# Kernel tuning notes

Measured on AMD Instinct MI355X. Metric: run time of the kernel, lower is better.

The kernel has to match this reference:

```python
import math
import jax
import jax.numpy as jnp
from jax import lax
import numpy as np

D_MODEL = 1024
BATCH = 8
SEQ = 2048
DEPTH = 2
DEC_BATCH = 16
DEC_SEQ = 4096

HEAD_DIM = 64
GRID_W = 64
NA_HEADS = 8
NA_WIN_ROWS = 8
NA_WIN_COLS = 16
NA_QCOLS = 16
NA_KCOLS = 32
GQA_Q_HEADS = 8
GQA_KV_HEADS = 2
AXIAL_THETA = 10000.0
DIFF_HEADS = 8
D_FF = 4 * D_MODEL
ROPE_THETA = 10000.0
Q_BLOCK = 128
NORM_EPS = 1e-6
QK_NORM_EPS = 1e-6
SUBLN_EPS = 1e-5

A_WIDTH = NA_HEADS * HEAD_DIM
B_Q_WIDTH = GQA_Q_HEADS * HEAD_DIM
B_KV_WIDTH = GQA_KV_HEADS * HEAD_DIM
EVEN_IN = 3 * A_WIDTH + B_Q_WIDTH + 2 * B_KV_WIDTH
EVEN_OUT = A_WIDTH + B_Q_WIDTH
EVEN_SPLITS = [A_WIDTH, 2 * A_WIDTH, 3 * A_WIDTH, 3 * A_WIDTH + B_Q_WIDTH,
               3 * A_WIDTH + B_Q_WIDTH + B_KV_WIDTH]
DIFF_WIDTH = 2 * DIFF_HEADS * HEAD_DIM
ODD_IN = 3 * DIFF_WIDTH
ODD_SPLITS = [DIFF_WIDTH, 2 * DIFF_WIDTH]
N_EVEN = (DEPTH + 1) // 2
N_ODD = DEPTH // 2


def rmsnorm(x, g, eps=NORM_EPS):
    xf = x.astype(jnp.float32)
    y = xf * lax.rsqrt(jnp.mean(xf * xf, axis=-1, keepdims=True) + eps)
    return (y * g.astype(jnp.float32)).astype(x.dtype)


def rope_angles(pos, dim, theta):
    inv_freq = 1.0 / jnp.power(theta, jnp.arange(0, dim, 2, dtype=jnp.float32) / dim)
    ang = pos.astype(jnp.float32)[:, None] * inv_freq[None, :]
    return jnp.cos(ang), jnp.sin(ang)


def apply_rope(x, cos, sin):
    xf = x.astype(jnp.float32)
    half = xf.shape[-1] // 2
    x1, x2 = xf[..., :half], xf[..., half:]
    c = cos[None, :, None, :]
    s = sin[None, :, None, :]
    return jnp.concatenate([x1 * c - x2 * s, x2 * c + x1 * s], axis=-1).astype(x.dtype)


def apply_axial_rope(x, T):
    t = jnp.arange(T)
    half = x.shape[-1] // 2
    cr, sr = rope_angles(t // GRID_W, half, AXIAL_THETA)
    cc, sc = rope_angles(t % GRID_W, half, AXIAL_THETA)
    return jnp.concatenate([apply_rope(x[..., :half], cr, sr),
                            apply_rope(x[..., half:], cc, sc)], axis=-1)


def split_heads(z, n_heads, head_dim):
    B, T, _ = z.shape
    return z.reshape(B, T, n_heads, head_dim)


def neighbourhood_attention(q, k, v, rpb):
    B, T, H, dh = q.shape
    rows = T // GRID_W
    kr = min(NA_WIN_ROWS, rows)
    n_cb = GRID_W // NA_QCOLS
    qc = np.arange(GRID_W).reshape(n_cb, NA_QCOLS)
    band0 = np.clip(qc[:, 0] - NA_WIN_COLS // 2, 0, GRID_W - NA_KCOLS)
    kc = band0[:, None] + np.arange(NA_KCOLS)
    win0 = np.clip(qc - NA_WIN_COLS // 2, 0, GRID_W - NA_WIN_COLS)
    kcb = kc[:, None, :]
    col_mask = (kcb >= win0[..., None]) & (kcb < win0[..., None] + NA_WIN_COLS)
    dcol = np.clip(kcb - qc[..., None] + (NA_WIN_COLS - 1), 0, 2 * NA_WIN_COLS - 2)
    rpb_col = rpb[:, :, dcol]
    mask6 = jnp.asarray(col_mask)[None, None, :, :, None, :]
    qg = q.reshape(B, rows, GRID_W, H, dh)
    kg = k.reshape(B, rows, GRID_W, H, dh)
    vg = v.reshape(B, rows, GRID_W, H, dh)
    scale = dh ** -0.5

    def one_row(r):
        r0 = jnp.clip(r - kr // 2, 0, rows - kr)
        q_r = lax.dynamic_index_in_dim(qg, r, axis=1, keepdims=False).reshape(B, n_cb, NA_QCOLS, H, dh)
        k_r = lax.dynamic_slice_in_dim(kg, r0, kr, axis=1)[:, :, kc]
        v_r = lax.dynamic_slice_in_dim(vg, r0, kr, axis=1)[:, :, kc]
        s = jnp.einsum('bnqhd,brnkhd->bhnqrk', q_r, k_r).astype(jnp.float32) * scale
        drow = r0 + jnp.arange(kr) - r + (NA_WIN_ROWS - 1)
        bias = jnp.take(rpb_col, drow, axis=1).transpose(0, 2, 3, 1, 4)
        s = jnp.where(mask6, s + bias[None].astype(jnp.float32), -jnp.inf)
        p = jax.nn.softmax(s.reshape(B, H, n_cb, NA_QCOLS, kr * NA_KCOLS), axis=-1)
        p = p.reshape(B, H, n_cb, NA_QCOLS, kr, NA_KCOLS).astype(v.dtype)
        o = jnp.einsum('bhnqrk,brnkhd->bnqhd', p, v_r)
        return o.reshape(B, GRID_W, H, dh)

    out = lax.map(one_row, jnp.arange(rows))
    return out.transpose(1, 0, 2, 3, 4).reshape(B, T, H * dh)


def gqa_attention(q, k, v):
    B, T, Hq, dh = q.shape
    Hkv = k.shape[2]
    G = Hq // Hkv
    nblk = T // Q_BLOCK
    scale = dh ** -0.5
    qb = q.reshape(B, nblk, Q_BLOCK, Hkv, G, dh).transpose(1, 0, 2, 3, 4, 5)

    def one_block(q_blk):
        s = jnp.einsum('bqhgd,bkhd->bhgqk', q_blk, k).astype(jnp.float32) * scale
        p = jax.nn.softmax(s, axis=-1).astype(v.dtype)
        return jnp.einsum('bhgqk,bkhd->bqhgd', p, v)

    out = lax.map(one_block, qb)
    return out.transpose(1, 0, 2, 3, 4, 5).reshape(B, T, Hq * dh)


def diff_attention(q, k, v, lam):
    B, T, H2, dh = q.shape
    H = H2 // 2
    nblk = T // Q_BLOCK
    scale = dh ** -0.5
    qb = q.reshape(B, nblk, Q_BLOCK, H, 2, dh).transpose(1, 0, 2, 3, 4, 5)
    kk = k.reshape(B, T, H, 2, dh)

    def one_block(q_blk):
        s = jnp.einsum('bqhcd,bkhcd->bhcqk', q_blk, kk).astype(jnp.float32) * scale
        p = jax.nn.softmax(s, axis=-1)
        a = (p[:, :, 0] - lam * p[:, :, 1]).astype(v.dtype)
        return jnp.einsum('bhqk,bkhe->bqhe', a, v)

    out = lax.map(one_block, qb)
    return out.transpose(1, 0, 2, 3, 4).reshape(B, T, H, 2 * dh)


def encoder_trunk(x, ln_mix_e, w_in_e, rpb, q_norm_b, k_norm_b, w_out_e,
                  ln_mix_o, w_in_o, lambda_q1, lambda_k1, lambda_q2, lambda_k2, subln_g, w_out_o,
                  ln_mlp, w_up, w_down, ln_f):
    B, T, _ = x.shape
    cos1, sin1 = rope_angles(jnp.arange(T), HEAD_DIM, ROPE_THETA)
    for layer in range(DEPTH):
        j = layer // 2
        if layer % 2 == 0:
            h = rmsnorm(x, ln_mix_e[j])
            proj = h @ w_in_e[j]
            qa, ka, va, qb, kb, vb = jnp.split(proj, EVEN_SPLITS, axis=-1)
            a_out = neighbourhood_attention(split_heads(qa, NA_HEADS, HEAD_DIM),
                                            split_heads(ka, NA_HEADS, HEAD_DIM),
                                            split_heads(va, NA_HEADS, HEAD_DIM), rpb[j])
            qb = apply_axial_rope(rmsnorm(split_heads(qb, GQA_Q_HEADS, HEAD_DIM), q_norm_b[j], QK_NORM_EPS), T)
            kb = apply_axial_rope(rmsnorm(split_heads(kb, GQA_KV_HEADS, HEAD_DIM), k_norm_b[j], QK_NORM_EPS), T)
            b_out = gqa_attention(qb, kb, split_heads(vb, GQA_KV_HEADS, HEAD_DIM))
            x = x + jnp.concatenate([a_out, b_out], axis=-1) @ w_out_e[j]
        else:
            h = rmsnorm(x, ln_mix_o[j])
            proj = h @ w_in_o[j]
            qc, kc, vc = jnp.split(proj, ODD_SPLITS, axis=-1)
            qc = apply_rope(split_heads(qc, 2 * DIFF_HEADS, HEAD_DIM), cos1, sin1)
            kc = apply_rope(split_heads(kc, 2 * DIFF_HEADS, HEAD_DIM), cos1, sin1)
            vc = split_heads(vc, DIFF_HEADS, 2 * HEAD_DIM)
            lam_init = 0.8 - 0.6 * math.exp(-0.3 * layer)
            lam = (jnp.exp(jnp.sum(lambda_q1[j].astype(jnp.float32) * lambda_k1[j].astype(jnp.float32)))
                   - jnp.exp(jnp.sum(lambda_q2[j].astype(jnp.float32) * lambda_k2[j].astype(jnp.float32)))
                   + lam_init)
            o = diff_attention(qc, kc, vc, lam)
            o = rmsnorm(o, subln_g[j], SUBLN_EPS) * (1.0 - lam_init)
            x = x + o.reshape(B, T, DIFF_WIDTH) @ w_out_o[j]
        h = rmsnorm(x, ln_mlp[layer])
        x = x + jnp.square(jax.nn.relu(h @ w_up[layer])) @ w_down[layer]
    return rmsnorm(x, ln_f)


def setup_inputs(seed: int = 0) -> dict:
    key = jax.random.key(seed)
    ks = jax.random.split(key, 24)
    f32 = jnp.float32

    def normal(k, shape, scale):
        return jax.random.normal(k, shape, dtype=f32) * scale

    def gain(k, shape):
        return 1.0 + 0.02 * jax.random.normal(k, shape, dtype=f32)

    return {
        "x_prompt": normal(ks[0], (BATCH, SEQ, D_MODEL), 1.0),
        "x_sample": normal(ks[1], (DEC_BATCH, DEC_SEQ, D_MODEL), 1.0),
        "ln_mix_e": gain(ks[2], (N_EVEN, D_MODEL)),
        "w_in_e": normal(ks[3], (N_EVEN, D_MODEL, EVEN_IN), D_MODEL ** -0.5),
        "rpb": normal(ks[4], (N_EVEN, NA_HEADS, 2 * NA_WIN_ROWS - 1, 2 * NA_WIN_COLS - 1), 0.02),
        "q_norm_b": gain(ks[5], (N_EVEN, HEAD_DIM)),
        "k_norm_b": gain(ks[6], (N_EVEN, HEAD_DIM)),
        "w_out_e": normal(ks[7], (N_EVEN, EVEN_OUT, D_MODEL), EVEN_OUT ** -0.5),
        "ln_mix_o": gain(ks[8], (N_ODD, D_MODEL)),
        "w_in_o": normal(ks[9], (N_ODD, D_MODEL, ODD_IN), D_MODEL ** -0.5),
        "lambda_q1": normal(ks[10], (N_ODD, HEAD_DIM), 0.1),
        "lambda_k1": normal(ks[11], (N_ODD, HEAD_DIM), 0.1),
        "lambda_q2": normal(ks[12], (N_ODD, HEAD_DIM), 0.1),
        "lambda_k2": normal(ks[13], (N_ODD, HEAD_DIM), 0.1),
        "subln_g": gain(ks[14], (N_ODD, 2 * HEAD_DIM)),
        "w_out_o": normal(ks[15], (N_ODD, DIFF_WIDTH, D_MODEL), DIFF_WIDTH ** -0.5),
        "ln_mlp": gain(ks[16], (DEPTH, D_MODEL)),
        "w_up": normal(ks[17], (DEPTH, D_MODEL, D_FF), D_MODEL ** -0.5),
        "w_down": normal(ks[18], (DEPTH, D_FF, D_MODEL), D_FF ** -0.5),
        "ln_f": gain(ks[19], (D_MODEL,)),
    }


def reference(x_prompt, x_sample, ln_mix_e, w_in_e, rpb, q_norm_b, k_norm_b, w_out_e,
              ln_mix_o, w_in_o, lambda_q1, lambda_k1, lambda_q2, lambda_k2, subln_g, w_out_o,
              ln_mlp, w_up, w_down, ln_f):
    y_prompt = encoder_trunk(x_prompt, ln_mix_e, w_in_e, rpb, q_norm_b, k_norm_b, w_out_e,
                             ln_mix_o, w_in_o, lambda_q1, lambda_k1, lambda_q2, lambda_k2, subln_g, w_out_o,
                             ln_mlp, w_up, w_down, ln_f)
    y_sample = encoder_trunk(x_sample, ln_mix_e, w_in_e, rpb, q_norm_b, k_norm_b, w_out_e,
                             ln_mix_o, w_in_o, lambda_q1, lambda_k1, lambda_q2, lambda_k2, subln_g, w_out_o,
                             ln_mlp, w_up, w_down, ln_f)
    return (y_prompt, y_sample)
```

## Files before the change

kernel.hip:

```cpp
#include <hip/hip_runtime.h>
#include <hip/hip_cooperative_groups.h>
#include <cstdio>
#include <cstdint>
namespace cg = cooperative_groups;
namespace pg8 {
#define PG8_LAS __attribute__((address_space(3)))
typedef unsigned short bf16_t;
typedef short bf16x8 __attribute__((ext_vector_type(8)));
typedef float f32x4 __attribute__((ext_vector_type(4)));
typedef unsigned u32x4 __attribute__((ext_vector_type(4)));
constexpr int BM = 256, BK = 64, HALF = 128, HTB = HALF * BK * 2  , STAGE_BYTES = 8 * HTB, NXCD = 8, WGM = 8;

__host__ __device__ __forceinline__ int lds_byte(int r, int c) { const int st = (r >> 4) * 2 + (c >> 5), rr = r & 15, cc = c & 31, ob = rr * 64 + cc * 2; return st * 1024 + (ob ^ (((ob >> 9) & 1) << 5)); }
__host__ __device__ __forceinline__ void stage_rc(int b, int& R, int& C) { const int st = b / 1024, sb = b % 1024, swz = sb ^ (((sb >> 9) & 1) << 5); R = (st >> 1) * 16 + swz / 64; C = (st & 1) * 32 + (swz % 64) / 2; }
__host__ __device__ __forceinline__ int perm32(int rho) { const int n = rho >> 4, i = rho & 15; return 8 * (i >> 2) + 4 * n + (i & 3); }

struct Unit { int pm, pn; };
struct Gemm { const bf16_t* A; const bf16_t* Bt; int M, N, K; };

struct StaticOrder {
    int nM, nN, nwg, G, c;
    __host__ __device__ void init(int M, int N, int G_, int c_) { nM = M / BM; nN = N / BM; nwg = nM * nN; G = G_; c = c_; }
    __host__ __device__ bool next(int i, Unit& u) const {
        const long L = (long)i * G + c; if (L >= nwg) return false;
// ... 455 lines not shown
#pragma unroll
        for (int i = 0; i < 16; ++i) mx = max3f(mx, s0[i], s1[i]);
        mx *= sc;
    }
    mx = fmaxf(mx, __shfl_xor(mx, 32));
    const float m_new = fmaxf(m_run, mx);
    if (__any(m_new > m_run)) {
        const float alpha = __builtin_amdgcn_exp2f(m_run - m_new);
        l_run *= alpha;
#pragma unroll
        for (int db = 0; db < NDB; ++db)
#pragma unroll
            for (int i = 0; i < 16; ++i) o[db][i] *= alpha;
        m_run = m_new;
    }
    float rs = 0.f;
    if (NA) {
#pragma unroll
        for (int i = 0; i < 16; ++i) { s0[i] = __builtin_amdgcn_exp2f(s0[i] - m_new); s1[i] = __builtin_amdgcn_exp2f(s1[i] - m_new); rs += s0[i] + s1[i]; }
    } else {
#pragma unroll
        for (int i = 0; i < 16; ++i) { s0[i] = __builtin_amdgcn_exp2f(fmaf(s0[i], sc, -m_new)); s1[i] = __builtin_amdgcn_exp2f(fmaf(s1[i], sc, -m_new)); rs += s0[i] + s1[i]; }
    }
    l_run += rs;
    bf16x8 pa[4];
    {
        u32x4 w;
        w.x = pk2(s0[0], s0[1]); w.y = pk2(s0[2], s0[3]); w.z = pk2(s0[4], s0[5]); w.w = pk2(s0[6], s0[7]); pa[0] = __builtin_bit_cast(bf16x8, w);
        w.x = pk2(s0[8], s0[9]); w.y = pk2(s0[10], s0[11]); w.z = pk2(s0[12], s0[13]); w.w = pk2(s0[14], s0[15]); pa[1] = __builtin_bit_cast(bf16x8, w);
        w.x = pk2(s1[0], s1[1]); w.y = pk2(s1[2], s1[3]); w.z = pk2(s1[4], s1[5]); w.w = pk2(s1[6], s1[7]); pa[2] = __builtin_bit_cast(bf16x8, w);
        w.x = pk2(s1[8], s1[9]); w.y = pk2(s1[10], s1[11]); w.z = pk2(s1[12], s1[13]); w.w = pk2(s1[14], s1[15]); pa[3] = __builtin_bit_cast(bf16x8, w);
    }
    if (NDB == 2) {
#pragma unroll
        for (int s = 0; s < 4; ++s) {
            o[0] = MFMA32(__builtin_shufflevector(vlo[0][s], vhh[0][s], 0, 1, 2, 3, 4, 5, 6, 7), pa[s], o[0]);
            o[1] = MFMA32(__builtin_shufflevector(vlo[NPRE - 1][s], vhh[NPRE - 1][s], 0, 1, 2, 3, 4, 5, 6, 7), pa[s], o[1]);
        }
    } else {
        s16x4 clo[4], chh[4];
#pragma unroll
        for (int s = 0; s < 4; ++s) { clo[s] = vtr(Vb + s * 1024); chh[s] = vtr(Vb + s * 1024 + 512); }
#pragma unroll
        for (int db = 0; db < NDB; ++db) {
            s16x4 nlo[4], nhh[4];
            if (db + 1 < NDB) {
#pragma unroll
                for (int s = 0; s < 4; ++s) { nlo[s] = vtr(Vb + (db + 1) * 4096 + s * 1024); nhh[s] = vtr(Vb + (db + 1) * 4096 + s * 1024 + 512); }
            }
#pragma unroll
            for (int s = 0; s < 4; ++s) o[db] = MFMA32(__builtin_shufflevector(clo[s], chh[s], 0, 1, 2, 3, 4, 5, 6, 7), pa[s], o[db]);
            if (db + 1 < NDB) {
#pragma unroll
                for (int s = 0; s < 4; ++s) { clo[s] = nlo[s]; chh[s] = nhh[s]; }
            }
        }
    }
}

template <int DV, bool NA>
__device__ __forceinline__ void flash_pass(char* lds, const bf16_t* Qw, const bf16_t* Kh, const bf16_t* Vh, int pitch,
                                           int tb, int te, int wb, int we, float sc, int na_qc0, int na_r, f32x16 (&o)[DV / 32], float& l_tot) {
    constexpr int NVL = DV / 64, NDB = DV / 32;
    int tid_ = threadIdx.x; asm volatile("" : "+v"(tid_));
    const int tid = tid_, lane = tid & 63, r32 = lane & 31, hi = lane >> 5;
    bf16x8 qf[4];
#pragma unroll
    for (int d0 = 0; d0 < 4; ++d0) qf[d0] = *(const bf16x8*)(Qw + (size_t)r32 * pitch + d0 * 16 + hi * 8);
    float m_run = -1e30f, l_run = 0.f;
#pragma unroll
    for (int db = 0; db < NDB; ++db)
#pragma unroll
        for (int i = 0; i < 16; ++i) o[db][i] = 0.f;
    const int krow = tid >> 3, kch = tid & 7;
    const int kdst = krow * 128 + ((kch ^ ((krow >> 1) & 7)) << 4);
    const bf16_t* ksrc = Kh + (size_t)krow * pitch + kch * 8;
    int vdst[NVL]; const bf16_t* vsrc[NVL];
#pragma unroll
    for (int i = 0; i < NVL; ++i) {
        const int vrow = (NVL == 1) ? (tid >> 3) : ((tid >> 4) + 32 * i), vch = (NVL == 1) ? (tid & 7) : (tid & 15), d = vch * 8;
        vdst[i] = ((d >> 5) * 8 + (vrow >> 3)) * 512 + (vrow & 7) * 64 + (d & 31) * 2;
        vsrc[i] = Vh + (size_t)vrow * pitch + d;
    }
    const size_t tstride = (size_t)64 * pitch;
    u32x4 kA, vA[NVL], kB, vB[NVL];
#define FP_LOAD(K_, V_, tt) do { K_ = *(const u32x4*)(ksrc + (size_t)(tt) * tstride); _Pragma("unroll") for (int i_ = 0; i_ < NVL; ++i_) V_[i_] = *(const u32x4*)(vsrc[i_] + (size_t)(tt) * tstride); } while (0)
#define FP_WRITE(K_, V_, bb) do { *(u32x4*)(lds + A_KOFF + (bb) * 8192 + kdst) = K_; _Pragma("unroll") for (int i_ = 0; i_ < NVL; ++i_) *(u32x4*)(lds + A_VOFF + (bb) * 16384 + vdst[i_]) = V_[i_]; } while (0)
    FP_LOAD(kA, vA, tb);
    FP_WRITE(kA, vA, 0);
    if (tb + 1 < te) FP_LOAD(kA, vA, tb + 1);
    __syncthreads();
    const int koff = r32 * 128;
    const int vlane = (4 * hi + ((lane & 15) >> 2)) * 64 + ((lane >> 4) & 1) * 32 + (lane & 3) * 8;
    for (int t = tb; t < te; t += 2) {
        if (t + 2 < te) FP_LOAD(kB, vB, t + 2);
        if (t >= wb && t < we) tile_compute<DV, NA>(lds, 0, t, qf, koff, vlane, r32, hi, sc, na_qc0, na_r, o, m_run, l_run);
        if (t + 1 < te) FP_WRITE(kA, vA, 1);
        __syncthreads();
        if (t + 1 >= te) break;
        if (t + 3 < te) FP_LOAD(kA, vA, t + 3);
        if (t + 1 >= wb && t + 1 < we) tile_compute<DV, NA>(lds, 1, t + 1, qf, koff, vlane, r32, hi, sc, na_qc0, na_r, o, m_run, l_run);
        if (t + 2 < te) FP_WRITE(kB, vB, 0);
        __syncthreads();
    }
#undef FP_LOAD
#undef FP_WRITE
    l_tot = l_run + __shfl_xor(l_run, 32);
}

#define VTR_ASM(dst, addr, off) asm volatile("ds_read_b64_tr_b16 %0, %1 offset:%2" : "=&v"(dst) : "v"(addr), "i"(off) : "memory")
#define VSET_WAIT(L, H) asm volatile("s_waitcnt lgkmcnt(0)" : "+v"(L[0]), "+v"(L[1]), "+v"(L[2]), "+v"(L[3]), "+v"(H[0]), "+v"(H[1]), "+v"(H[2]), "+v"(H[3]) :: "memory")
template <int DV, int KOFFB, int VOFFB>
__device__ __forceinline__ void dense_step(char* lds, const bf16x8 (&qf)[4], int koff, int vlane, int r32, int hi, float sc,
                                           f32x16& s0, f32x16& s1, f32x16 (&o)[DV / 32], float& m_run, float& l_run) {
    constexpr int NDB = DV / 32;
    const char* Kb = lds + KOFFB;
    const LAS char* Vb = (const LAS char*)(lds + VOFFB + vlane);
    const unsigned vaddr = (unsigned)(uintptr_t)(lds + vlane);
    constexpr int VO = VOFFB;
    bf16x8 kf0[4], kf1[4];
#pragma unroll
    for (int d0 = 0; d0 < 4; ++d0) {
        const int off = koff + (((2 * d0 + hi) ^ ((r32 >> 1) & 7)) << 4);
        kf0[d0] = *(const bf16x8*)(Kb + off);
        kf1[d0] = *(const bf16x8*)(Kb + 4096 + off);
    }
    s16x4 vlo[2][4], vhh[2][4];
    if (NDB == 2) {
#pragma unroll
        for (int g = 0; g < 2; ++g)
#pragma unroll
            for (int s = 0; s < 4; ++s) { vlo[g][s] = vtr(Vb + g * 4096 + s * 1024); vhh[g][s] = vtr(Vb + g * 4096 + s * 1024 + 512); }
    }
    asm volatile("s_nop 15\n\ts_nop 7" : "+v"(s0), "+v"(s1));
    float mx = -1e30f, mxb = -1e30f;
#pragma unroll
    for (int i = 0; i < 16; i += 2) { mx = max3f(mx, s0[i], s1[i]); mxb = max3f(mxb, s0[i + 1], s1[i + 1]); }
    mx = fmaxf(mx, mxb) * sc;
    mx = fmaxf(mx, __shfl_xor(mx, 32));
    const float m_new = fmaxf(m_run, mx);
    if (__any(m_new > m_run)) {
        const float alpha = __builtin_amdgcn_exp2f(m_run - m_new);
        l_run *= alpha;
#pragma unroll
        for (int db = 0; db < NDB; ++db)
#pragma unroll
            for (int i = 0; i < 16; ++i) o[db][i] *= alpha;
        m_run = m_new;
    }
    s16x4 alo[4], ahh[4], blo[4], bhh[4];
    if (NDB == 4) {
        VTR_ASM(alo[0], vaddr, VO + 0 * 4096); VTR_ASM(ahh[0], vaddr, VO + 0 * 4096 + 512); VTR_ASM(alo[1], vaddr, VO + 1 * 4096); VTR_ASM(ahh[1], vaddr, VO + 1 * 4096 + 512);
        VTR_ASM(alo[2], vaddr, VO + 2 * 4096); VTR_ASM(ahh[2], vaddr, VO + 2 * 4096 + 512); VTR_ASM(alo[3], vaddr, VO + 3 * 4096); VTR_ASM(ahh[3], vaddr, VO + 3 * 4096 + 512);
    }
    f32x16 n0, n1;
#pragma unroll
    for (int i = 0; i < 16; ++i) { n0[i] = 0.f; n1[i] = 0.f; }
#pragma unroll
    for (int d0 = 0; d0 < 4; ++d0) { n0 = MFMA32(kf0[d0], qf[d0], n0); n1 = MFMA32(kf1[d0], qf[d0], n1); }
    float rs = 0.f;
#pragma unroll
    for (int i = 0; i < 16; ++i) { s0[i] = __builtin_amdgcn_exp2f(fmaf(s0[i], sc, -m_new)); s1[i] = __builtin_amdgcn_exp2f(fmaf(s1[i], sc, -m_new)); rs += s0[i] + s1[i]; }
    l_run += rs;
    bf16x8 pa[4];
    {
        u32x4 w;
        w.x = pk2(s0[0], s0[1]); w.y = pk2(s0[2], s0[3]); w.z = pk2(s0[4], s0[5]); w.w = pk2(s0[6], s0[7]); pa[0] = __builtin_bit_cast(bf16x8, w);
        w.x = pk2(s0[8], s0[9]); w.y = pk2(s0[10], s0[11]); w.z = pk2(s0[12], s0[13]); w.w = pk2(s0[14], s0[15]); pa[1] = __builtin_bit_cast(bf16x8, w);
        w.x = pk2(s1[0], s1[1]); w.y = pk2(s1[2], s1[3]); w.z = pk2(s1[4], s1[5]); w.w = pk2(s1[6], s1[7]); pa[2] = __builtin_bit_cast(bf16x8, w);
        w.x = pk2(s1[8], s1[9]); w.y = pk2(s1[10], s1[11]); w.z = pk2(s1[12], s1[13]); w.w = pk2(s1[14], s1[15]); pa[3] = __builtin_bit_cast(bf16x8, w);
    }
    if (NDB == 2) {
#pragma unroll
        for (int s = 0; s < 4; ++s) {
            o[0] = MFMA32(__builtin_shufflevector(vlo[0][s], vhh[0][s], 0, 1, 2, 3, 4, 5, 6, 7), pa[s], o[0]);
            o[1] = MFMA32(__builtin_shufflevector(vlo[1][s], vhh[1][s], 0, 1, 2, 3, 4, 5, 6, 7), pa[s], o[1]);
        }
        s0 = n0; s1 = n1;
#pragma unroll
        for (int i = 0; i < 16; ++i) { __builtin_amdgcn_sched_group_barrier(0x008, 1, 0); __builtin_amdgcn_sched_group_barrier(0x002, 6, 0); }
    } else {
#pragma unroll
        for (int i = 0; i < 8; ++i) { __builtin_amdgcn_sched_group_barrier(0x008, 1, 0); __builtin_amdgcn_sched_group_barrier(0x002, 12, 0); }
        __builtin_amdgcn_sched_barrier(0);
#define PV4(L, H, S_) do { _Pragma("unroll") for (int db_ = 0; db_ < 4; ++db_) o[db_] = MFMA32(__builtin_shufflevector(L[db_], H[db_], 0, 1, 2, 3, 4, 5, 6, 7), pa[S_], o[db_]); } while (0)
#define VRD4(L, H, S_) do { VTR_ASM(L[0], vaddr, VO + 0 * 4096 + (S_) * 1024); VTR_ASM(H[0], vaddr, VO + 0 * 4096 + (S_) * 1024 + 512); VTR_ASM(L[1], vaddr, VO + 1 * 4096 + (S_) * 1024); VTR_ASM(H[1], vaddr, VO + 1 * 4096 + (S_) * 1024 + 512); \
                             VTR_ASM(L[2], vaddr, VO + 2 * 4096 + (S_) * 1024); VTR_ASM(H[2], vaddr, VO + 2 * 4096 + (S_) * 1024 + 512); VTR_ASM(L[3], vaddr, VO + 3 * 4096 + (S_) * 1024); VTR_ASM(H[3], vaddr, VO + 3 * 4096 + (S_) * 1024 + 512); } while (0)
        VSET_WAIT(alo, ahh); VRD4(blo, bhh, 1); __builtin_amdgcn_sched_barrier(0);
        PV4(alo, ahh, 0); __builtin_amdgcn_sched_barrier(0);
        VSET_WAIT(blo, bhh); VRD4(alo, ahh, 2); __builtin_amdgcn_sched_barrier(0);
        PV4(blo, bhh, 1); __builtin_amdgcn_sched_barrier(0);
        VSET_WAIT(alo, ahh); VRD4(blo, bhh, 3); __builtin_amdgcn_sched_barrier(0);
        PV4(alo, ahh, 2); __builtin_amdgcn_sched_barrier(0);
        VSET_WAIT(blo, bhh); __builtin_amdgcn_sched_barrier(0);
        PV4(blo, bhh, 3);
#undef PV4
#undef VRD4
        s0 = n0; s1 = n1;
    }
}

template <int DV>
__device__ __forceinline__ void flash_pass_dense(char* lds, const bf16_t* Qw, const bf16_t* Kh, const bf16_t* Vh, int pitch, int NT, float sc,
                                                 f32x16 (&o)[DV / 32], float& l_tot) {
    constexpr int NVL = DV / 64, NDB = DV / 32;
    int tid_ = threadIdx.x; asm volatile("" : "+v"(tid_));
    const int tid = tid_, lane = tid & 63, r32 = lane & 31, hi = lane >> 5;
    if (__builtin_amdgcn_readfirstlane(tid >> 6) >= 4) __builtin_amdgcn_s_setprio(1);
    bf16x8 qf[4];
#pragma unroll
    for (int d0 = 0; d0 < 4; ++d0) qf[d0] = *(const bf16x8*)(Qw + (size_t)r32 * pitch + d0 * 16 + hi * 8);
    float m_run = -1e30f, l_run = 0.f;
#pragma unroll
    for (int db = 0; db < NDB; ++db)
#pragma unroll
        for (int i = 0; i < 16; ++i) o[db][i] = 0.f;
    const int krow = tid >> 3, kch = tid & 7;
    const int kdst = krow * 128 + ((kch ^ ((krow >> 1) & 7)) << 4);
    const bf16_t* ksrc = Kh + (size_t)krow * pitch + kch * 8;
    int vdst[NVL]; const bf16_t* vsrc[NVL];
#pragma unroll
    for (int i = 0; i < NVL; ++i) {
        const int vrow = (NVL == 1) ? (tid >> 3) : ((tid >> 4) + 32 * i), vch = (NVL == 1) ? (tid & 7) : (tid & 15), d = vch * 8;
        vdst[i] = ((d >> 5) * 8 + (vrow >> 3)) * 512 + (vrow & 7) * 64 + (d & 31) * 2;
        vsrc[i] = Vh + (size_t)vrow * pitch + d;
    }
    const size_t tstride = (size_t)64 * pitch;
    const int last = NT - 1;
    u32x4 kA, vA[NVL], kB, vB[NVL];
#define FD_LOADK(K_, tt) do { K_ = *(const u32x4*)(ksrc + (size_t)min((tt), last) * tstride); } while (0)
#define FD_LOADV(V_, tt) do { _Pragma("unroll") for (int i_ = 0; i_ < NVL; ++i_) V_[i_] = *(const u32x4*)(vsrc[i_] + (size_t)min((tt), last) * tstride); } while (0)
#define FD_WRITEK(K_, bb) do { *(u32x4*)(lds + A_KOFF + (bb) * 8192 + kdst) = K_; } while (0)
#define FD_WRITEV(V_, bb) do { _Pragma("unroll") for (int i_ = 0; i_ < NVL; ++i_) *(u32x4*)(lds + A_VOFF + (bb) * 16384 + vdst[i_]) = V_[i_]; } while (0)
    if (NVL == 1) {
        FD_LOADK(kA, 0); FD_LOADV(vA, 0); FD_LOADK(kB, 1); FD_LOADV(vB, 1);
        *(u32x4*)(lds + 0 * 8192 + kdst) = kA; *(u32x4*)(lds + 32768 + 0 * 8192 + vdst[0]) = vA[0];
        *(u32x4*)(lds + 1 * 8192 + kdst) = kB; *(u32x4*)(lds + 32768 + 1 * 8192 + vdst[0]) = vB[0];
        FD_LOADK(kA, 2);
        *(u32x4*)(lds + 2 * 8192 + kdst) = kA;
    } else {
        FD_LOADK(kA, 0); FD_LOADV(vA, 0); FD_LOADK(kB, 1);
        FD_WRITEK(kA, 0); FD_WRITEV(vA, 0); FD_WRITEK(kB, 1);
        FD_LOADK(kA, 2); FD_LOADV(vA, 1);
    }
    __syncthreads();
    const int koff = r32 * 128;
    const int vlane = (4 * hi + ((lane & 15) >> 2)) * 64 + ((lane >> 4) & 1) * 32 + (lane & 3) * 8;
    f32x16 s0, s1;
    {
#pragma unroll
        for (int i = 0; i < 16; ++i) { s0[i] = 0.f; s1[i] = 0.f; }
        const char* Kb = lds + A_KOFF;
#pragma unroll
        for (int d0 = 0; d0 < 4; ++d0) {
            const int off = koff + (((2 * d0 + hi) ^ ((r32 >> 1) & 7)) << 4);
            const bf16x8 k0 = *(const bf16x8*)(Kb + off), k1 = *(const bf16x8*)(Kb + 4096 + off);
            s0 = MFMA32(k0, qf[d0], s0); s1 = MFMA32(k1, qf[d0], s1);
        }
    }
    __syncthreads();
    if (NVL == 1) {
#define FD4_WK(K_, j) do { *(u32x4*)(lds + (j) * 8192 + kdst) = K_; } while (0)
#define FD4_WV(V_, j) do { *(u32x4*)(lds + 32768 + (j) * 8192 + vdst[0]) = V_[0]; } while (0)
    for (int t = 0; t < NT; t += 4) {
        FD_LOADK(kA, t + 3); FD_LOADV(vA, t + 2); FD_LOADK(kB, t + 4); FD_LOADV(vB, t + 3);
        dense_step<DV, 1 * 8192, 32768 + 0 * 8192>(lds, qf, koff, vlane, r32, hi, sc, s0, s1, o, m_run, l_run);
        dense_step<DV, 2 * 8192, 32768 + 1 * 8192>(lds, qf, koff, vlane, r32, hi, sc, s0, s1, o, m_run, l_run);
        FD4_WK(kA, 3); FD4_WV(vA, 2); FD4_WK(kB, 0); FD4_WV(vB, 3);
        __syncthreads();
        FD_LOADK(kA, t + 5); FD_LOADV(vA, t + 4); FD_LOADK(kB, t + 6); FD_LOADV(vB, t + 5);
        dense_step<DV, 3 * 8192, 32768 + 2 * 8192>(lds, qf, koff, vlane, r32, hi, sc, s0, s1, o, m_run, l_run);
        dense_step<DV, 0 * 8192, 32768 + 3 * 8192>(lds, qf, koff, vlane, r32, hi, sc, s0, s1, o, m_run, l_run);
        FD4_WK(kA, 1); FD4_WV(vA, 0); FD4_WK(kB, 2); FD4_WV(vB, 1);
        __syncthreads();
    }
#undef FD4_WK
#undef FD4_WV
    } else {
    for (int t = 0; t < NT; t += 2) {
        dense_step<DV, A_KOFF + 8192, A_VOFF>(lds, qf, koff, vlane, r32, hi, sc, s0, s1, o, m_run, l_run);
        FD_WRITEK(kA, 0); FD_WRITEV(vA, 1);
        FD_LOADK(kA, t + 3); FD_LOADV(vA, t + 2);
        __syncthreads();
        dense_step<DV, A_KOFF, A_VOFF + 16384>(lds, qf, koff, vlane, r32, hi, sc, s0, s1, o, m_run, l_run);
        FD_WRITEK(kA, 1); FD_WRITEV(vA, 0);
        FD_LOADK(kA, t + 4); FD_LOADV(vA, t + 3);
        __syncthreads();
    }
    }
#undef FD_LOADK
#undef FD_LOADV
#undef FD_WRITEK
#undef FD_WRITEV
    __builtin_amdgcn_s_setprio(0);
    l_tot = l_run + __shfl_xor(l_run, 32);
}

__device__ __forceinline__ void store_o64(const f32x16 (&o)[2], float inv, bf16_t* orow  , int hi) {
#pragma unroll
    for (int db = 0; db < 2; ++db)
#pragma unroll
        for (int g = 0; g < 4; ++g) {
            u32x2 w; w.x = pk2(o[db][4 * g] * inv, o[db][4 * g + 1] * inv); w.y = pk2(o[db][4 * g + 2] * inv, o[db][4 * g + 3] * inv);
            *(u32x2*)(orow + 32 * db + 8 * g + 4 * hi) = w;
        }
}

__device__ __forceinline__ void seq_of_unit(int v, int& b, int& h, int& qb, int& T, int& rowbase) {
    if (v < 2048) { qb = v & 15; h = (v >> 4) & 7; b = v >> 7; T = 4096; rowbase = MP + b * 4096; }
    else { const int x = v - 2048; qb = x & 7; h = (x >> 3) & 7; b = x >> 6; T = 2048; rowbase = b * 2048; }
}

#define XB_TMO      128
#define XB_XCNT(j)  (256  + 64 * (j))
#define XB_XSUB(j)  (1280 + 64 * (j))
#define XB_XGEN(j)  (2304 + 64 * (j))
#define XB_TOP      3328
#define XB_TOPGEN   3392
#define XCD_BAR_WORDS 3456
#define XB_SPIN_CAP (1u << 18)

__device__ __forceinline__ unsigned xb_ld(unsigned* p)              { return __hip_atomic_load(p, __ATOMIC_RELAXED, __HIP_MEMORY_SCOPE_AGENT); }
__device__ __forceinline__ unsigned xb_add(unsigned* p, unsigned v) { return __hip_atomic_fetch_add(p, v, __ATOMIC_RELAXED, __HIP_MEMORY_SCOPE_AGENT); }
__device__ __forceinline__ unsigned xb_xcc_id() { return (unsigned)__builtin_amdgcn_s_getreg((3 << 11) | 20) & 0xFu; }
#define XB_SPIN(cond, bar) do { unsigned _sp = 0; while (cond) { __builtin_amdgcn_s_sleep(1); \
    if ((++_sp & 255u) == 0u) { if (xb_ld(&(bar)[XB_TMO])) break; if (_sp > XB_SPIN_CAP) { atomicAdd(&(bar)[XB_TMO], 1u); break; } } } } while (0)

struct XcdBarrier {
    unsigned* bar; unsigned x;
    volatile LAS unsigned* st;
};

__device__ __forceinline__ XcdBarrier xcd_barrier_post(unsigned* bar, volatile LAS unsigned* st) {
    XcdBarrier b; b.bar = bar; b.x = xb_xcc_id(); b.st = st;
    if (threadIdx.x == 0) (void)xb_add(&bar[XB_XCNT(b.x)], 1u);
    return b;
}
__device__ __forceinline__ void xcd_barrier_complete(unsigned* bar, unsigned x, unsigned& nloc, unsigned& nx) {
    const unsigned G = gridDim.x * gridDim.y * gridDim.z;
    unsigned sum, cnt, mine, sp = 0u;
    for (;;) {
        sum = 0u; cnt = 0u; mine = 0u;
#pragma unroll
        for (unsigned j = 0; j < 16; ++j) { const unsigned c = xb_ld(&bar[XB_XCNT(j)]); sum += c; cnt += (c > 0u) ? 1u : 0u; mine = (j == x) ? c : mine; }
        if (sum == G) break;
        __builtin_amdgcn_s_sleep(1);
        if ((++sp & 255u) == 0u) { if (xb_ld(&bar[XB_TMO])) break; if (sp > XB_SPIN_CAP) { atomicAdd(&bar[XB_TMO], 1u); break; } }
    }
    nloc = mine > 0u ? mine : 1u; nx = cnt > 0u ? cnt : 1u;
}

__device__ __forceinline__ void xcd_barrier(const XcdBarrier& b) {
    asm volatile("s_waitcnt vmcnt(0)" ::: "memory");
    __syncthreads();
    if (threadIdx.x == 0) {
        unsigned* bar = b.bar;
        __builtin_amdgcn_s_waitcnt(0);
        unsigned nloc = b.st[0], nx = b.st[1];
        if (nloc == 0u) { xcd_barrier_complete(bar, b.x, nloc, nx); b.st[0] = nloc; b.st[1] = nx; }
        const unsigned old = xb_add(&bar[XB_XSUB(b.x)], 1u);
        const unsigned gen = old / nloc;
        if (old + 1u == (gen + 1u) * nloc) {
            __builtin_amdgcn_fence(__ATOMIC_RELEASE, "agent");
            asm volatile("s_waitcnt vmcnt(0)" ::: "memory");
            const unsigned og = xb_add(&bar[XB_TOP], 1u);
            const unsigned tg = og / nx;
            if (og + 1u == (tg + 1u) * nx) xb_add(&bar[XB_TOPGEN], 1u);
            else XB_SPIN(xb_ld(&bar[XB_TOPGEN]) == tg, bar);
            __builtin_amdgcn_fence(__ATOMIC_ACQUIRE, "agent");
            xb_add(&bar[XB_XGEN(b.x)], 1u);
            asm volatile("s_waitcnt vmcnt(0)" ::: "memory");
        } else {
            XB_SPIN(xb_ld(&bar[XB_XGEN(b.x)]) == gen, bar);
            __builtin_amdgcn_fence(__ATOMIC_ACQUIRE, "agent");
            asm volatile("s_waitcnt vmcnt(0)" ::: "memory");
        }
    }
    __syncthreads();
}

struct Ctx {
    Params P; char* lds; int tid, lane, wave, G, bid, gw, NGW, vcu;
    float* X; bf16_t *Hb, *PROJ, *ATT, *HID, *WinE, *WoutE, *WinO, *WoutO, *Wup, *Wdn; float *ropeC, *ropeS, *axC, *axS, *rss;
};
__device__ __forceinline__ void ctx_init(Ctx& C, const Params& P, char* lds) {
    C.P = P; C.lds = lds; C.tid = threadIdx.x; C.lane = C.tid & 63; C.wave = __builtin_amdgcn_readfirstlane(C.tid >> 6);
    C.G = gridDim.x; C.bid = blockIdx.x; C.vcu = (C.G % 8 == 0) ? (C.bid % 8) * (C.G / 8) + C.bid / 8 : C.bid; C.gw = C.bid * NWAVES + C.wave; C.NGW = C.G * NWAVES;
    unsigned char* ws = P.ws; C.X = P.out;
    C.Hb = (bf16_t*)(ws + WS_H); C.PROJ = (bf16_t*)(ws + WS_PROJ); C.ATT = (bf16_t*)(ws + WS_ATT); C.HID = (bf16_t*)(ws + WS_HID);
    C.WinE = (bf16_t*)(ws + WS_WINE); C.WoutE = (bf16_t*)(ws + WS_WOUTE); C.WinO = (bf16_t*)(ws + WS_WINO); C.WoutO = (bf16_t*)(ws + WS_WOUTO);
    C.Wup = (bf16_t*)(ws + WS_WUP); C.Wdn = (bf16_t*)(ws + WS_WDN);
    C.ropeC = (float*)(ws + WS_ROPE_C); C.ropeS = (float*)(ws + WS_ROPE_S); C.axC = (float*)(ws + WS_AX_C); C.axS = (float*)(ws + WS_AX_S); C.rss = (float*)(ws + WS_RSS);
}

__device__ __forceinline__ void ph_prologue(const Ctx& C) {
    const Params& P = C.P; const int lane = C.lane;
    float* scr = (float*)(C.lds + C.wave * 16384);
    constexpr int I_INE = 16 * (NE / 32), I_SQ = 16 * 32, I_UP = 16 * (FF / 32), I_DN = 64 * 32;
    constexpr int NITEMS = I_INE + I_SQ + I_UP + I_DN;
    for (int it = C.gw; it < NITEMS; it += C.NGW) {
        int r = it;
        if (r < I_INE) { transpose_item(P.in[3], DM, NE, C.WinE, scr, r, lane, 0, P.in[2]); continue; } r -= I_INE;
        if (r < I_SQ) { transpose_item(P.in[7], DM, DM, C.WoutE, scr, r, lane, -1, nullptr); continue; } r -= I_SQ;
        if (r < I_UP) { transpose_item(P.in[17], DM, FF, C.Wup, scr, r, lane, -1, P.in[16]); continue; } r -= I_UP;
        transpose_item(P.in[18], FF, DM, C.Wdn, scr, r, lane, -1, nullptr);
    }
    for (int idx = C.bid * NTHREADS + C.tid; idx < 4096 * 32; idx += C.G * NTHREADS) {
        const int t = idx >> 5, i = idx & 31;
        const float inv = exp2f(-(float)(2 * i) * (1.f / 64.f) * 13.287712379549449f);
        float c, s; cs_of((float)t * inv, c, s); C.ropeC[idx] = c; C.ropeS[idx] = s;
    }
    for (int idx = C.bid * NTHREADS + C.tid; idx < 64 * 16; idx += C.G * NTHREADS) {
        const int p = idx >> 4, i = idx & 15;
        const float inv = exp2f(-(float)(2 * i) * (1.f / 32.f) * 13.287712379549449f);
        float c, s; cs_of((float)p * inv, c, s); C.axC[idx] = c; C.axS[idx] = s;
    }
    for (int m = C.gw; m < MT; m += 2 * C.NGW) {
        const int m2 = m + C.NGW;
        const float* src = (m < MP) ? P.in[0] + (size_t)m * DM : P.in[1] + (size_t)(m - MP) * DM;
        if (m2 < MT) {
            const float* src2 = (m2 < MP) ? P.in[0] + (size_t)m2 * DM : P.in[1] + (size_t)(m2 - MP) * DM;
            cvt_row_bf16_x2(src, src2, C.Hb + (size_t)m * DM, C.Hb + (size_t)m2 * DM, C.rss + (size_t)m * 16, C.rss + (size_t)m2 * 16, lane);
        } else cvt_row_bf16(src, C.Hb + (size_t)m * DM, C.rss + (size_t)m * 16, lane);
    }
}
__device__ __forceinline__ void ph_weights_late(const Ctx& C, int first) {
    const Params& P = C.P; const int lane = C.lane;
    float* scr = (float*)(C.lds + C.wave * 16384);
    constexpr int I_SQ = 16 * 32, I_INO = 16 * (NO / 32), I_UP = 16 * (FF / 32), I_DN = 64 * 32;
    constexpr int NITEMS = I_INO + I_SQ + I_UP + I_DN;
    const int nw = (C.G - first) * NWAVES;
    for (int it = (C.bid - first) * NWAVES + C.wave; it < NITEMS; it += nw) {
        int r = it;
        if (r < I_INO) { transpose_item(P.in[9], DM, NO, C.WinO, scr, r, lane, 1, P.in[8]); continue; } r -= I_INO;
        if (r < I_SQ) { transpose_item(P.in[15], DM, DM, C.WoutO, scr, r, lane, -1, nullptr); continue; } r -= I_SQ;
        if (r < I_UP) { transpose_item(P.in[17] + (size_t)DM * FF, DM, FF, C.Wup + (size_t)DM * FF, scr, r, lane, -1, P.in[16] + DM); continue; } r -= I_UP;
        transpose_item(P.in[18] + (size_t)DM * FF, FF, DM, C.Wdn + (size_t)DM * FF, scr, r, lane, -1, nullptr);
    }
}
template <class Epi>
__device__ __forceinline__ void ph_gemm(const Ctx& C, const bf16_t* A, const bf16_t* Bt, int N, int K, const Epi& E) {
    pg8::Gemm g{A, Bt, MT, N, K}; pg8::StaticOrder S; S.init(MT, N, C.G, C.bid);
// ... 186 lines not shown
```

Measured before the change: 7.849 ms.

## Stream K/V tiles into LDS with direct global-to-LDS loads in dense flash pass

In the DV=128 dense flash-attention path, the register-staged K/V loads and LDS writes are replaced with global_load_lds transfers issued one step ahead, each followed by a vmcnt(0) wait before the barrier. The V transposed-read schedule in dense_step also now issues the second V sub-tile read up front instead of interleaving it. The aim is to drop register staging and VALU store work and to overlap loads with MFMA compute. In exchange, the full vmcnt wait each half-step may expose load latency, and the per-wave DMA address mapping must match the existing swizzled LDS layout.

Result: no change. 7.776 ms (median of 2 runs) (-0.9%).

```diff
diff --git a/kernel.hip b/kernel.hip
--- a/kernel.hip
+++ b/kernel.hip
@@ -631,6 +631,8 @@
     if (NDB == 4) {
         VTR_ASM(alo[0], vaddr, VO + 0 * 4096); VTR_ASM(ahh[0], vaddr, VO + 0 * 4096 + 512); VTR_ASM(alo[1], vaddr, VO + 1 * 4096); VTR_ASM(ahh[1], vaddr, VO + 1 * 4096 + 512);
         VTR_ASM(alo[2], vaddr, VO + 2 * 4096); VTR_ASM(ahh[2], vaddr, VO + 2 * 4096 + 512); VTR_ASM(alo[3], vaddr, VO + 3 * 4096); VTR_ASM(ahh[3], vaddr, VO + 3 * 4096 + 512);
+        VTR_ASM(blo[0], vaddr, VO + 0 * 4096 + 1024); VTR_ASM(bhh[0], vaddr, VO + 0 * 4096 + 1024 + 512); VTR_ASM(blo[1], vaddr, VO + 1 * 4096 + 1024); VTR_ASM(bhh[1], vaddr, VO + 1 * 4096 + 1024 + 512);
+        VTR_ASM(blo[2], vaddr, VO + 2 * 4096 + 1024); VTR_ASM(bhh[2], vaddr, VO + 2 * 4096 + 1024 + 512); VTR_ASM(blo[3], vaddr, VO + 3 * 4096 + 1024); VTR_ASM(bhh[3], vaddr, VO + 3 * 4096 + 1024 + 512);
     }
     f32x16 n0, n1;
 #pragma unroll
@@ -665,9 +667,9 @@
 #define PV4(L, H, S_) do { _Pragma("unroll") for (int db_ = 0; db_ < 4; ++db_) o[db_] = MFMA32(__builtin_shufflevector(L[db_], H[db_], 0, 1, 2, 3, 4, 5, 6, 7), pa[S_], o[db_]); } while (0)
 #define VRD4(L, H, S_) do { VTR_ASM(L[0], vaddr, VO + 0 * 4096 + (S_) * 1024); VTR_ASM(H[0], vaddr, VO + 0 * 4096 + (S_) * 1024 + 512); VTR_ASM(L[1], vaddr, VO + 1 * 4096 + (S_) * 1024); VTR_ASM(H[1], vaddr, VO + 1 * 4096 + (S_) * 1024 + 512); \
                              VTR_ASM(L[2], vaddr, VO + 2 * 4096 + (S_) * 1024); VTR_ASM(H[2], vaddr, VO + 2 * 4096 + (S_) * 1024 + 512); VTR_ASM(L[3], vaddr, VO + 3 * 4096 + (S_) * 1024); VTR_ASM(H[3], vaddr, VO + 3 * 4096 + (S_) * 1024 + 512); } while (0)
-        VSET_WAIT(alo, ahh); VRD4(blo, bhh, 1); __builtin_amdgcn_sched_barrier(0);
+        VSET_WAIT(alo, ahh); VSET_WAIT(blo, bhh); __builtin_amdgcn_sched_barrier(0);
         PV4(alo, ahh, 0); __builtin_amdgcn_sched_barrier(0);
-        VSET_WAIT(blo, bhh); VRD4(alo, ahh, 2); __builtin_amdgcn_sched_barrier(0);
+        VRD4(alo, ahh, 2); __builtin_amdgcn_sched_barrier(0);
         PV4(blo, bhh, 1); __builtin_amdgcn_sched_barrier(0);
         VSET_WAIT(alo, ahh); VRD4(blo, bhh, 3); __builtin_amdgcn_sched_barrier(0);
         PV4(alo, ahh, 2); __builtin_amdgcn_sched_barrier(0);
@@ -707,6 +709,19 @@
     const size_t tstride = (size_t)64 * pitch;
     const int last = NT - 1;
     u32x4 kA, vA[NVL], kB, vB[NVL];
+    const int wv = __builtin_amdgcn_readfirstlane(tid >> 6);
+    const int krd = 8 * wv + (lane >> 3);
+    const bf16_t* kdma = Kh + (size_t)krd * pitch + 8 * ((lane & 7) ^ ((krd >> 1) & 7));
+    const int vj = wv >> 1, vdb0 = (2 * wv) & 3, vdb1 = (2 * wv + 1) & 3;
+    const bf16_t* vdma0 = Vh + (size_t)(16 * vj + 8 * (lane >> 5) + ((lane >> 2) & 7)) * pitch + 32 * vdb0 + 8 * (lane & 3);
+    const bf16_t* vdma1 = vdma0 + 32 * (vdb1 - vdb0);
+    LAS unsigned char* ldsk = (LAS unsigned char*)lds + A_KOFF + wv * 1024;
+    LAS unsigned char* ldsv0 = (LAS unsigned char*)lds + A_VOFF + vdb0 * 4096 + vj * 1024;
+    LAS unsigned char* ldsv1 = (LAS unsigned char*)lds + A_VOFF + vdb1 * 4096 + vj * 1024;
+#define GD_DMA(tk, kb, tv, vb) do { \
+        __builtin_amdgcn_global_load_lds((const unsigned*)(kdma + (size_t)min((tk), last) * tstride), (LAS unsigned*)(ldsk + (kb) * 8192), 16, 0, 0); \
+        __builtin_amdgcn_global_load_lds((const unsigned*)(vdma0 + (size_t)min((tv), last) * tstride), (LAS unsigned*)(ldsv0 + (vb) * 16384), 16, 0, 0); \
+        __builtin_amdgcn_global_load_lds((const unsigned*)(vdma1 + (size_t)min((tv), last) * tstride), (LAS unsigned*)(ldsv1 + (vb) * 16384), 16, 0, 0); } while (0)
 #define FD_LOADK(K_, tt) do { K_ = *(const u32x4*)(ksrc + (size_t)min((tt), last) * tstride); } while (0)
 #define FD_LOADV(V_, tt) do { _Pragma("unroll") for (int i_ = 0; i_ < NVL; ++i_) V_[i_] = *(const u32x4*)(vsrc[i_] + (size_t)min((tt), last) * tstride); } while (0)
 #define FD_WRITEK(K_, bb) do { *(u32x4*)(lds + A_KOFF + (bb) * 8192 + kdst) = K_; } while (0)
@@ -718,9 +733,9 @@
         FD_LOADK(kA, 2);
         *(u32x4*)(lds + 2 * 8192 + kdst) = kA;
     } else {
-        FD_LOADK(kA, 0); FD_LOADV(vA, 0); FD_LOADK(kB, 1);
-        FD_WRITEK(kA, 0); FD_WRITEV(vA, 0); FD_WRITEK(kB, 1);
-        FD_LOADK(kA, 2); FD_LOADV(vA, 1);
+        GD_DMA(0, 0, 0, 0);
+        __builtin_amdgcn_global_load_lds((const unsigned*)(kdma + (size_t)1 * tstride), (LAS unsigned*)(ldsk + 8192), 16, 0, 0);
+        asm volatile("s_waitcnt vmcnt(0)" ::: "memory");
     }
     __syncthreads();
     const int koff = r32 * 128;
@@ -757,16 +772,17 @@
 #undef FD4_WV
     } else {
     for (int t = 0; t < NT; t += 2) {
+        GD_DMA(t + 2, 0, t + 1, 1);
         dense_step<DV, A_KOFF + 8192, A_VOFF>(lds, qf, koff, vlane, r32, hi, sc, s0, s1, o, m_run, l_run);
-        FD_WRITEK(kA, 0); FD_WRITEV(vA, 1);
-        FD_LOADK(kA, t + 3); FD_LOADV(vA, t + 2);
+        asm volatile("s_waitcnt vmcnt(0)" ::: "memory");
         __syncthreads();
+        GD_DMA(t + 3, 1, t + 2, 0);
         dense_step<DV, A_KOFF, A_VOFF + 16384>(lds, qf, koff, vlane, r32, hi, sc, s0, s1, o, m_run, l_run);
-        FD_WRITEK(kA, 1); FD_WRITEV(vA, 0);
-        FD_LOADK(kA, t + 4); FD_LOADV(vA, t + 3);
+        asm volatile("s_waitcnt vmcnt(0)" ::: "memory");
         __syncthreads();
     }
     }
+#undef GD_DMA
 #undef FD_LOADK
 #undef FD_LOADV
 #undef FD_WRITEK
```
